# Optimization experiments

Measured on AMD Instinct MI355X. Metric: run time of the kernel, lower is better.

The kernel has to match this reference:

```python
import math
import jax
import jax.numpy as jnp
from jax import lax

D_MODEL = 1024
BATCH = 8
SEQ = 8192
DEPTH = 2

GRID_W = 64
CTX_LEN = 256
EPS = 1e-6

HY_WIDTH = 384
HY_ORDER = 2
HY_BANDS = 8
HY_FEAT = 1 + 2 * HY_BANDS
HY_FILTER_HIDDEN = 64
HY_FILTER_OUT = 2 * HY_ORDER * HY_WIDTH
HY_MIN_DECAY = -math.log(1e-2) / 1.5
HY_MAX_DECAY = -math.log(1e-2) / 0.3

S5_WIDTH = 384
S5_GROUP = 16
S5_GROUPS = S5_WIDTH // S5_GROUP
S5_STATE = 64
S5_MIN_STEP = 1e-3
S5_MAX_STEP = 1e-1

MLA_HEADS = 8
MLA_NOPE = 64
MLA_ROPE = 32
MLA_V = 64
MLA_Q_LORA = 512
MLA_KV_LORA = 256
MLA_WIDTH = MLA_HEADS * MLA_V
MLA_SCALE = (MLA_NOPE + MLA_ROPE) ** -0.5
ROPE_THETA = 10000.0
Q_BLOCK = 128

FFN_HIDDEN = 2816

N_BRANCH = 3
COL_S5 = 0
COL_KV = COL_S5 + S5_WIDTH
COL_KR = COL_KV + MLA_KV_LORA
COL_Q = COL_KR + MLA_ROPE
COL_HY = COL_Q + MLA_Q_LORA
COL_GATE = COL_HY + (HY_ORDER + 1) * HY_WIDTH
IN_WIDTH = COL_GATE + N_BRANCH * D_MODEL
CTX_SIDE_COLS = COL_Q


def rmsnorm(x, g):
    xf = x.astype(jnp.float32)
    y = xf * lax.rsqrt(jnp.mean(xf * xf, axis=-1, keepdims=True) + EPS)
    return (y * g.astype(jnp.float32)).astype(x.dtype)


def dwconv3(x, w, b):
    xp = jnp.pad(x, ((0, 0), (1, 1), (0, 0)))
    return xp[:, :-2] * w[0] + xp[:, 1:-1] * w[1] + xp[:, 2:] * w[2] + b


def hyena_filters(L, f_w1, f_b1, f_w2, f_b2, f_w3, f_freq, f_decay):
    t = jnp.arange(L, dtype=jnp.float32)[:, None]
    t_norm = t / L
    bands = jnp.arange(1, HY_BANDS + 1, dtype=jnp.float32)
    ang = (2.0 * math.pi / L) * t * bands
    feats = jnp.concatenate([t_norm, jnp.cos(ang), jnp.sin(ang)], axis=-1)
    freq = f_freq.astype(jnp.float32)
    z = jnp.sin(freq * (feats @ f_w1.astype(jnp.float32) + f_b1.astype(jnp.float32)))
    z = jnp.sin(freq * (z @ f_w2.astype(jnp.float32) + f_b2.astype(jnp.float32)))
    h = (z @ f_w3.astype(jnp.float32)) * jnp.exp(-t_norm * jnp.abs(f_decay.astype(jnp.float32)))
    h = h.reshape(L, 2, HY_ORDER, HY_WIDTH)
    h = h / jnp.sum(jnp.abs(h), axis=(0, 1), keepdims=True)
    return h[:, 0], h[:, 1]


def bidir_long_conv(u, hf, hb, bias):
    L = u.shape[1]
    C = u.shape[2]
    taps = jnp.concatenate([hf, jnp.zeros((1, C), hf.dtype), hb[:0:-1]], axis=0)
    u_f = jnp.fft.rfft(u.astype(jnp.float32), n=2 * L, axis=1)
    t_f = jnp.fft.rfft(taps, n=2 * L, axis=0)
    y = jnp.fft.irfft(u_f * t_f[None], n=2 * L, axis=1)[:, :L]
    return (y + u.astype(jnp.float32) * bias.astype(jnp.float32)).astype(u.dtype)


def hyena(p, conv_w, conv_b, hf, hb, bias):
    z = dwconv3(p, conv_w, conv_b)
    parts = jnp.split(z, HY_ORDER + 1, axis=-1)
    u = parts[0]
    for o in range(HY_ORDER):
        u = parts[o + 1] * bidir_long_conv(u, hf[:, o], hb[:, o], bias[o])
    return u


def s5_discretize(lam_re, lam_im, log_step, b_re, b_im):
    lam = lax.complex(lam_re.astype(jnp.float32), lam_im.astype(jnp.float32))
    step = jnp.exp(log_step.astype(jnp.float32))[:, None]
    a_bar = jnp.exp(lam * step)
    b_bar = ((a_bar - 1.0) / lam)[..., None] * lax.complex(b_re.astype(jnp.float32), b_im.astype(jnp.float32))
    return a_bar, b_bar


def _linear_recurrence_combine(left, right):
    a_l, b_l = left
    a_r, b_r = right
    return a_r * a_l, a_r * b_l + b_r


def s5_states(u, a_bar, b_bar, h0):
    L = u.shape[1]
    bu = jnp.einsum('blgc,gnc->blgn', u.astype(jnp.complex64), b_bar)
    if h0 is not None:
        bu = bu.at[:, 0].add(a_bar * h0)
    a = jnp.broadcast_to(a_bar, (1, L) + a_bar.shape)
    _, h = lax.associative_scan(_linear_recurrence_combine, (a, bu), axis=1)
    return h


def s5_readout(h, c_mat):
    return jnp.real(jnp.einsum('blgn,gcn->blgc', h, c_mat))


def s5_glu(y, w_glu):
    y = jax.nn.gelu(y)
    a, g = jnp.split(y @ w_glu.astype(jnp.float32), 2, axis=-1)
    return a * jax.nn.sigmoid(g)


def _flip(s, flip):
    return s[:, ::-1] if flip else s


def s5_branch(u, uc, lam_re, lam_im, log_step, b_re, b_im, c_re, c_im, d_skip, w_glu, with_ctx_out):
    B, L, _ = u.shape
    Lc = uc.shape[1]
    uf = u.astype(jnp.float32)
    ucf = uc.astype(jnp.float32)
    ug = uf.reshape(B, L, S5_GROUPS, S5_GROUP)
    ucg = ucf.reshape(B, Lc, S5_GROUPS, S5_GROUP)
    d32 = d_skip.astype(jnp.float32)
    y = d32 * uf
    yc = d32 * ucf if with_ctx_out else None
    for d in range(2):
        a_bar, b_bar = s5_discretize(lam_re[d], lam_im[d], log_step[d], b_re[d], b_im[d])
        c_mat = lax.complex(c_re[d].astype(jnp.float32), c_im[d].astype(jnp.float32))
        flip = d == 1
        hc = s5_states(_flip(ucg, flip), a_bar, b_bar, None)
        h = s5_states(_flip(ug, flip), a_bar, b_bar, hc[:, -1])
        y = y + _flip(s5_readout(h, c_mat), flip).reshape(B, L, S5_WIDTH)
        if with_ctx_out:
            yc = yc + _flip(s5_readout(hc, c_mat), flip).reshape(B, Lc, S5_WIDTH)
    out = s5_glu(y, w_glu).astype(u.dtype)
    out_c = s5_glu(yc, w_glu).astype(uc.dtype) if with_ctx_out else None
    return out, out_c


def axial_rope_tables(L):
    rows = L // GRID_W
    row = jnp.repeat(jnp.arange(rows, dtype=jnp.float32), GRID_W)
    col = jnp.tile(jnp.arange(GRID_W, dtype=jnp.float32), rows)
    n_ax = MLA_ROPE // 4
    inv = ROPE_THETA ** (-jnp.arange(n_ax, dtype=jnp.float32) / n_ax)
    ang = jnp.concatenate([row[:, None] * inv, col[:, None] * inv], axis=-1)
    return jnp.cos(ang), jnp.sin(ang)


def apply_rope(x, cos, sin):
    half = x.shape[-1] // 2
    x1 = x[..., :half].astype(jnp.float32)
    x2 = x[..., half:].astype(jnp.float32)
    c = cos[None, :, None, :]
    s = sin[None, :, None, :]
    return jnp.concatenate([x1 * c - x2 * s, x1 * s + x2 * c], axis=-1).astype(x.dtype)


def mla_keys_values(p_kv, p_kr, g_kv, w_ukv, rope):
    B, L, _ = p_kv.shape
    kv = (rmsnorm(p_kv, g_kv) @ w_ukv).reshape(B, L, MLA_HEADS, MLA_NOPE + MLA_V)
    k_nope, v = kv[..., :MLA_NOPE], kv[..., MLA_NOPE:]
    k_rope = p_kr[:, :, None, :]
    if rope is not None:
        k_rope = apply_rope(k_rope, rope[0], rope[1])
    k = jnp.concatenate([k_nope, jnp.broadcast_to(k_rope, (B, L, MLA_HEADS, MLA_ROPE))], axis=-1)
    return k, v


def mla_queries(p_q, g_q, w_uq, rope):
    B, L, _ = p_q.shape
    q = (rmsnorm(p_q, g_q) @ w_uq).reshape(B, L, MLA_HEADS, MLA_NOPE + MLA_ROPE)
    q_nope, q_rope = q[..., :MLA_NOPE], q[..., MLA_NOPE:]
    if rope is not None:
        q_rope = apply_rope(q_rope, rope[0], rope[1])
    return jnp.concatenate([q_nope, q_rope], axis=-1) * MLA_SCALE


def attention(q, k, v):
    s = jnp.einsum('bqhd,bkhd->bhqk', q, k, preferred_element_type=jnp.float32)
    p = jax.nn.softmax(s, axis=-1)
    return jnp.einsum('bhqk,bkhd->bqhd', p.astype(v.dtype), v)


def blocked_attention(q, k, v):
    B, L, H, Dk = q.shape
    nb = L // Q_BLOCK
    qb = q.reshape(B, nb, Q_BLOCK, H, Dk).transpose(1, 0, 2, 3, 4)
    ob = lax.map(lambda q_blk: attention(q_blk, k, v), qb)
    return ob.transpose(1, 0, 2, 3, 4).reshape(B, L, H, ob.shape[-1])


def merge_branches(p_gate, y_hy, y_s5, y_mla, w_br_hy, w_br_s5, w_br_mla, w_o):
    g_hy, g_s5, g_mla = jnp.split(jax.nn.sigmoid(p_gate), N_BRANCH, axis=-1)
    merged = g_hy * (y_hy @ w_br_hy) + g_s5 * (y_s5 @ w_br_s5) + g_mla * (y_mla @ w_br_mla)
    return merged @ w_o


def conv_ffn(h, w_up, conv_w, conv_b, w_down):
    a = dwconv3(h @ w_up, conv_w, conv_b)
    u, g = jnp.split(a, 2, axis=-1)
    return (jax.nn.silu(u) * g) @ w_down


def setup_inputs(seed: int = 0) -> dict:
    key = jax.random.key(seed)
    ks = iter(jax.random.split(key, 64))

    def nrm(shape, scale):
        return jax.random.normal(next(ks), shape, jnp.float32) * scale

    def gain(shape):
        return 1.0 + nrm(shape, 0.01)

    D = D_MODEL
    G, N, CG = S5_GROUPS, S5_STATE, S5_GROUP
    HID = HY_FILTER_HIDDEN
    n_idx = jnp.arange(N, dtype=jnp.float32)
    return {
        "x": nrm((BATCH, SEQ, D), 1.0),
        "c": nrm((BATCH, D), 1.0),
        "ctx": nrm((BATCH, CTX_LEN, D), 1.0),
        "c_ctx": nrm((D,), 1.0),
        "w_mod": nrm((DEPTH, D, 6 * D), 0.5 * D ** -0.5),
        "b_mod": nrm((DEPTH, 6 * D), 0.01),
        "norm1_g": gain((DEPTH, D)),
        "norm2_g": gain((DEPTH, D)),
        "w_in": nrm((DEPTH, D, IN_WIDTH), D ** -0.5),
        "hy_conv_w": nrm((DEPTH, 3, (HY_ORDER + 1) * HY_WIDTH), 3 ** -0.5),
        "hy_conv_b": nrm((DEPTH, (HY_ORDER + 1) * HY_WIDTH), 0.01),
        "hy_f_w1": nrm((DEPTH, HY_FEAT, HID), HY_FEAT ** -0.5),
        "hy_f_b1": nrm((DEPTH, HID), 0.1),
        "hy_f_w2": nrm((DEPTH, HID, HID), HID ** -0.5),
        "hy_f_b2": nrm((DEPTH, HID), 0.1),
        "hy_f_w3": nrm((DEPTH, HID, HY_FILTER_OUT), HID ** -0.5),
        "hy_f_freq": 1.0 + nrm((DEPTH, HID), 0.1),
        "hy_f_decay": jax.random.uniform(next(ks), (DEPTH, HY_FILTER_OUT), jnp.float32, HY_MIN_DECAY, HY_MAX_DECAY),
        "hy_bias": nrm((DEPTH, HY_ORDER, HY_WIDTH), 1.0),
        "s5_lam_re": -0.5 + nrm((DEPTH, 2, G, N), 0.01),
        "s5_lam_im": math.pi * n_idx + nrm((DEPTH, 2, G, N), 0.01),
# ... rest of the reference not shown
```

## Files before the change

kernel.hip:

```cpp
#include <hip/hip_runtime.h>
#include <hip/hip_cooperative_groups.h>
#include <cstdio>
namespace cg = cooperative_groups;

typedef _Float16 h16;
typedef _Float16 h16x8 __attribute__((ext_vector_type(8)));
typedef _Float16 h16x4 __attribute__((ext_vector_type(4)));
typedef float f32x4 __attribute__((ext_vector_type(4)));
typedef float f32x16 __attribute__((ext_vector_type(16)));
#define DI __device__ __forceinline__

constexpr int DM = 1024, NBATCH = 8, SEQ = 8192, CTXL = 256, TLAT = 65536, TCTX = 2048, TT = 67584;
constexpr int KEYS = SEQ + CTXL;
constexpr int NTHREADS = 256;
constexpr float EPS = 1e-6f;
constexpr float QSCALE = 0.10206207261596575f * 1.4426950408889634f;

constexpr int LD1 = 1088, LD2 = 2880;
constexpr long WT_WIN = 0, WT_WGATE = WT_WIN + 2432L * LD1, WT_UKV = WT_WGATE + 3072L * LD1, WT_UQ = WT_UKV + 1024L * 256,
               WT_GLU = WT_UQ + 1024L * 512, WT_BRHY = WT_GLU + 768L * 384, WT_BRS5 = WT_BRHY + 1024L * 384,
               WT_BRMLA = WT_BRS5 + 1024L * 384, WT_WO = WT_BRMLA + 1024L * 512, WT_UP = WT_WO + 1024L * LD1,
               WT_DOWN = WT_UP + 5632L * LD1, WT_LAYER = WT_DOWN + 1024L * LD2;
constexpr size_t al256(size_t x) { return (x + 255) / 256 * 256; }
constexpr size_t OFF_WT = 0;
// ... 494 lines not shown
#endif
  fft_fwd1(X);
}

DI float block_sum(float v, float* red) {
  v = wave_sum(v);
  __syncthreads();
  if ((tidx() & 63) == 0) red[tidx() >> 6] = v;
  __syncthreads();
  const float r = red[0] + red[1] + red[2] + red[3];
  __syncthreads();
  return r;
}
DI void item_filter(const Params& P, int layer, int oc, char* smem) {
  float2* X = reinterpret_cast<float2*>(smem); float* red = reinterpret_cast<float*>(smem + 65536);
  const int tid = tidx();
  const float* z2 = reinterpret_cast<const float*>(P.ws + OFF_Z2) + (long)layer * SEQ * 64;
  const float* w3 = P.in[I_FW3] + (long)layer * 64 * 1536; const float* dec = P.in[I_FDECAY] + layer * 1536;
  const int colf = oc, colb = 768 + oc;
  const float df = fabsf(dec[colf]), db = fabsf(dec[colb]);
  float lsum = 0.f;
#pragma unroll 2
  for (int i = 0; i < 32; ++i) {
    const int t = tid + 256 * i; const float* zr = z2 + (long)t * 64;
    float af = 0.f, ab = 0.f;
#pragma unroll 8
    for (int k = 0; k < 64; ++k) { const float z = zr[k]; af += z * w3[k * 1536 + colf]; ab += z * w3[k * 1536 + colb]; }
    const float tn = (float)t * (1.f / 8192.f);
    af *= __expf(-tn * df); ab *= __expf(-tn * db);
    lsum += fabsf(af) + fabsf(ab);
    X[t] = make_float2(af, ab);
  }
  const float nrm = block_sum(lsum, red);
  const float sc = 0.5f / 8192.f / nrm;
  float ev[32];
  float2* F = reinterpret_cast<float2*>(P.ws + OFF_FILT) + (long)oc * 2 * 8192;
#pragma unroll
  for (int i = 0; i < 32; ++i) {
    const int n = tid + 256 * i; const float lo = X[n].x; const float hi = n > 0 ? X[8192 - n].y : 0.f;
    ev[i] = (lo + hi) * sc; F[8192 + n] = make_float2((lo - hi) * sc, 0.f);
  }
  __syncthreads();
#pragma unroll
  for (int i = 0; i < 32; ++i) X[tid + 256 * i] = make_float2(ev[i], 0.f);
  __syncthreads();
  fft_fwd(X);
#pragma unroll 4
  for (int i = 0; i < 32; ++i) F[tid + 256 * i] = X[tid + 256 * i];
  __syncthreads();
#pragma unroll 4
  for (int i = 0; i < 32; ++i) { const int n = tid + 256 * i; const float d = F[8192 + n].x; const float2 w = twid(-(float)n * (1.f / 16384.f)); X[n] = make_float2(d * w.x, d * w.y); }
  __syncthreads();
  fft_fwd(X);
#pragma unroll 4
  for (int i = 0; i < 32; ++i) F[8192 + tid + 256 * i] = X[tid + 256 * i];
  __syncthreads();
}
DI void item_filter_ctx(const Params& P, int layer, int oc, char* smem) {
  float* red = reinterpret_cast<float*>(smem);
  const int t = tidx();
  const float* zr = reinterpret_cast<const float*>(P.ws + OFF_Z2C) + (long)layer * CTXL * 64 + t * 64;
  const float* w3 = P.in[I_FW3] + (long)layer * 64 * 1536; const float* dec = P.in[I_FDECAY] + layer * 1536;
  float af = 0.f, ab = 0.f;
  for (int k = 0; k < 64; ++k) { const float z = zr[k]; af += z * w3[k * 1536 + oc]; ab += z * w3[k * 1536 + 768 + oc]; }
  const float tn = (float)t * (1.f / 256.f);
  af *= __expf(-tn * fabsf(dec[oc])); ab *= __expf(-tn * fabsf(dec[768 + oc]));
  const float nrm = block_sum(fabsf(af) + fabsf(ab), red);
  float* T = reinterpret_cast<float*>(P.ws + OFF_TAPSC) + (long)oc * 512;
  T[t] = af / nrm; T[256 + t] = ab / nrm;
}

DI void phase_norm1(const Params& P, int layer, char* smem) {
  const int nfilt = 768 + (layer == 0 ? 768 : 0);
  for (int it = blockIdx.x; it < nfilt; it += gridDim.x) {
    if (it < 768) item_filter(P, layer, it, smem); else item_filter_ctx(P, layer, it - 768, smem);
  }
  normmod_rows(P, layer, 0, layer, TT, blockIdx.x, gridDim.x);
}

DI void phase_gemm_in(const Params& P, int layer, char* smem) {
  const int tid = tidx(), lane = tid & 63, wid = tid >> 6, wr = wid >> 1, wc = wid & 1, fr = lane & 15, fq = lane >> 4;
  const h16* H = reinterpret_cast<const h16*>(P.ws + OFF_H1);
  const h16* W = reinterpret_cast<const h16*>(P.ws + OFF_WT) + (long)layer * WT_LAYER + WT_WIN;
  h16* U = reinterpret_cast<h16*>(P.ws + OFF_U); h16* KV = reinterpret_cast<h16*>(P.ws + OFF_KVLAT); h16* QL = reinterpret_cast<h16*>(P.ws + OFF_QLAT);
  h16* PHY = reinterpret_cast<h16*>(P.ws + OFF_PHY); h16* PHYC = reinterpret_cast<h16*>(P.ws + OFF_PHYC); h16* Kb = reinterpret_cast<h16*>(P.ws + OFF_K);
  const float2* rope = reinterpret_cast<const float2*>(P.ws + OFF_ROPE);
  constexpr int NT = 19, MT = TT / 128;
  const TileWalk tw = tw_init(MT, NT);
  for (int tile = tw.lb; tile < tw_count(tw); tile += tw.nlb) {
    int mt, nt; tw_decode(tw, tile, mt, nt);
    f32x4 acc[4][4]; acc_zero(acc);
    gemm_kloop(acc, H + (long)mt * 128 * LD1, LD1, 0, 128, W + (long)nt * 128 * LD1, LD1, 1024, smem, opaque_tid());
    const int t0 = mt * 128; const Tok tk = tokinfo(t0);
    if (nt < 18) {
      float* Zs = reinterpret_cast<float*>(smem);
      const int t2 = tidx();
      if (nt < 9) {
        stage_acc(acc, Zs, t2);
        h16* dst; int ld, cb;
        if (nt < 3) { dst = U; ld = 384; cb = nt * 128; } else if (nt < 5) { dst = KV; ld = 256; cb = (nt - 3) * 128; } else { dst = QL; ld = 512; cb = (nt - 5) * 128; }
        copy_out_f16(Zs, dst, t0, ld, cb, t2);
      } else {
        stage_acc_t(acc, Zs, t2);
        h16* base = tk.ctx ? PHYC + (long)tk.b * 1152 * CTXL : PHY + (long)tk.b * 1152 * SEQ; const int lp = tk.ctx ? CTXL : SEQ;
        copy_out_f16(Zs, base, (nt - 9) * 128, lp, tk.pos, t2);
      }
      __syncthreads();
    } else {
      h16* R = reinterpret_cast<h16*>(smem);
      if (wc == 0) {
#pragma unroll
        for (int m = 0; m < 4; ++m)
#pragma unroll
          for (int j = 0; j < 4; ++j) {
            const int row = wr * 64 + m * 16 + fq * 4 + j; const int pos = tk.pos + row;
            float x1 = acc[m][0][j], x2 = acc[m][1][j];
            if (!tk.ctx) { const float2 cs = rope[pos * 16 + fr]; const float y1 = x1 * cs.x - x2 * cs.y, y2 = x1 * cs.y + x2 * cs.x; x1 = y1; x2 = y2; }
            R[row * 32 + fr] = (h16)x1; R[row * 32 + 16 + fr] = (h16)x2;
          }
      }
      __syncthreads();
      {
        const int t2 = tidx(); const int key0 = (tk.ctx ? SEQ : 0) + tk.pos;
#pragma unroll
        for (int it = 0; it < 2; ++it) {
          const int chunk = it * 256 + t2, row = chunk >> 2, part = chunk & 3;
          const uint4 v = *reinterpret_cast<const uint4*>(R + row * 32 + part * 8);
#pragma unroll
          for (int h = 0; h < 8; ++h) *reinterpret_cast<uint4*>(Kb + ((long)(tk.b * 8 + h) * KEYS + key0 + row) * 96 + 64 + part * 8) = v;
        }
      }
      __syncthreads();
    }
  }
}
DI void item_kv(const Params& P, int layer, int tile, char* smem) {
  const int tid = tidx(), lane = tid & 63, wid = tid >> 6, wr = wid >> 1, wc = wid & 1, fr = lane & 15, fq = lane >> 4;
  const int mt = tile >> 3, hd = tile & 7; const int t0 = mt * 128; const Tok tk = tokinfo(t0);
  const h16* A = reinterpret_cast<const h16*>(P.ws + OFF_KVLAT) + (long)t0 * 256;
  const h16* W = reinterpret_cast<const h16*>(P.ws + OFF_WT) + (long)layer * WT_LAYER + WT_UKV + (long)hd * 128 * 256;
  float* rs = reinterpret_cast<float*>(smem + 73728);
  row_rms(A, 256, 256, rs);
  f32x4 acc[4][4]; acc_zero(acc);
  gemm_kloop(acc, A, 256, 0, 128, W, 256, 256, smem, opaque_tid());
  h16* Kb = reinterpret_cast<h16*>(P.ws + OFF_K) + (long)(tk.b * 8 + hd) * KEYS * 96;
  h16* Vt = reinterpret_cast<h16*>(P.ws + OFF_VT) + (long)(tk.b * 8 + hd) * 64 * KEYS;
  const int key0 = (tk.ctx ? SEQ : 0) + tk.pos;
#pragma unroll
  for (int m = 0; m < 4; ++m) {
    const int r0 = wr * 64 + m * 16 + fq * 4;
    const float s0 = rs[r0], s1 = rs[r0 + 1], s2 = rs[r0 + 2], s3 = rs[r0 + 3];
#pragma unroll
    for (int n = 0; n < 4; ++n) {
      const int col = n * 16 + fr;
      if (wc == 0) {
        Kb[(long)(key0 + r0 + 0) * 96 + col] = (h16)(acc[m][n][0] * s0); Kb[(long)(key0 + r0 + 1) * 96 + col] = (h16)(acc[m][n][1] * s1);
        Kb[(long)(key0 + r0 + 2) * 96 + col] = (h16)(acc[m][n][2] * s2); Kb[(long)(key0 + r0 + 3) * 96 + col] = (h16)(acc[m][n][3] * s3);
      } else {
        h16x4 o; o[0] = (h16)(acc[m][n][0] * s0); o[1] = (h16)(acc[m][n][1] * s1); o[2] = (h16)(acc[m][n][2] * s2); o[3] = (h16)(acc[m][n][3] * s3);
        *reinterpret_cast<h16x4*>(Vt + (long)col * KEYS + key0 + r0) = o;
      }
    }
  }
  __syncthreads();
}
DI void item_q(const Params& P, int layer, int tile, char* smem) {
  const int tid = tidx(), lane = tid & 63, wid = tid >> 6, wr = wid >> 1, wc = wid & 1, fr = lane & 15, fq = lane >> 4;
  const int mt = tile >> 3, hd = tile & 7; const int t0 = mt * 128; const Tok tk = tokinfo(t0);
  const h16* A = reinterpret_cast<const h16*>(P.ws + OFF_QLAT) + (long)t0 * 512;
  const h16* W = reinterpret_cast<const h16*>(P.ws + OFF_WT) + (long)layer * WT_LAYER + WT_UQ + (long)hd * 128 * 512;
  float* rs = reinterpret_cast<float*>(smem + 73728);
  row_rms(A, 512, 512, rs);
  f32x4 acc[4][4]; acc_zero(acc);
  gemm_kloop(acc, A, 512, 0, 128, W, 512, 512, smem, opaque_tid());
  h16* Qb = reinterpret_cast<h16*>(P.ws + OFF_Q) + (long)(tk.b * 8 + hd) * KEYS * 96;
  const float2* rope = reinterpret_cast<const float2*>(P.ws + OFF_ROPE);
  const int q0 = (tk.ctx ? SEQ : 0) + tk.pos;
#pragma unroll
  for (int m = 0; m < 4; ++m)
#pragma unroll
    for (int j = 0; j < 4; ++j) {
      const int r = wr * 64 + m * 16 + fq * 4 + j; const float s = rs[r] * QSCALE;
      h16* qr = Qb + (long)(q0 + r) * 96;
      if (wc == 0) {
#pragma unroll
        for (int n = 0; n < 4; ++n) qr[n * 16 + fr] = (h16)(acc[m][n][j] * s);
      } else {
        float x1 = acc[m][0][j], x2 = acc[m][1][j];
        if (!tk.ctx) { const float2 cs = rope[(tk.pos + r) * 16 + fr]; const float y1 = x1 * cs.x - x2 * cs.y, y2 = x1 * cs.y + x2 * cs.x; x1 = y1; x2 = y2; }
        qr[64 + fr] = (h16)(x1 * s); qr[80 + fr] = (h16)(x2 * s);
      }
    }
  __syncthreads();
}
DI int s5_chunk_base(int b, int dir, int si) {
  if (si < 4) { const int cc = dir ? 3 - si : si; return TLAT + b * CTXL + cc * 64; }
  const int lc = dir ? 127 - (si - 4) : si - 4; return b * SEQ + lc * 64;
}
DI void s5_stage_u(const h16* __restrict__ U, int tokbase, int g, float* us) {
  const int lane = tidx() & 63;
  const h16* p = U + (long)(tokbase + lane) * 384 + g * 16;
  const h16x8 v0 = *reinterpret_cast<const h16x8*>(p), v1 = *reinterpret_cast<const h16x8*>(p + 8);
#pragma unroll
  for (int j = 0; j < 8; ++j) { us[lane * 16 + j] = (float)v0[j]; us[lane * 16 + 8 + j] = (float)v1[j]; }
}
DI void item_s5_pass1(const Params& P, int layer, int wtask, char* smem) {
  const int lane = tidx() & 63, wid = tidx() >> 6;
  float* us = reinterpret_cast<float*>(smem + wid * 12800);
  const int si = wtask % 132; int r = wtask / 132; const int g = r % 24; r /= 24; const int dir = r & 1, b = r >> 1;
  const long gi = (long)(layer * 2 + dir) * 24 + g;
  const float2 a = reinterpret_cast<const float2*>(P.ws + OFF_S5A)[gi * 64 + lane];
  const float2* Bb = reinterpret_cast<const float2*>(P.ws + OFF_S5B) + (gi * 64 + lane) * 16;
  float bre[16], bim[16];
#pragma unroll
  for (int c = 0; c < 16; ++c) { const float2 v = Bb[c]; bre[c] = v.x; bim[c] = v.y; }
  s5_stage_u(reinterpret_cast<const h16*>(P.ws + OFF_U), s5_chunk_base(b, dir, si), g, us);
  float hr = 0.f, hi = 0.f;
#pragma unroll 4
  for (int s = 0; s < 64; ++s) {
    const int tau = dir ? 63 - s : s;
    const float4* up = reinterpret_cast<const float4*>(us + tau * 16);
    float br = 0.f, bi = 0.f;
#pragma unroll
    for (int q = 0; q < 4; ++q) { const float4 u = up[q];
      br += bre[q * 4] * u.x + bre[q * 4 + 1] * u.y + bre[q * 4 + 2] * u.z + bre[q * 4 + 3] * u.w;
      bi += bim[q * 4] * u.x + bim[q * 4 + 1] * u.y + bim[q * 4 + 2] * u.z + bim[q * 4 + 3] * u.w; }
    const float nr = a.x * hr - a.y * hi + br, ni = a.x * hi + a.y * hr + bi; hr = nr; hi = ni;
  }
  reinterpret_cast<float2*>(P.ws + OFF_E)[((long)((b * 2 + dir) * 24 + g) * 132 + si) * 64 + lane] = make_float2(hr, hi);
}

DI float hy_dw(const h16* __restrict__ p, int t, int Ls, float w0, float w1, float w2, float bias) {
  const float xm_ = (float)p[max(t - 1, 0)], x0 = (float)p[t], xp_ = (float)p[min(t + 1, Ls - 1)];
  const float xm = t > 0 ? xm_ : 0.f, xp = t + 1 < Ls ? xp_ : 0.f;
  return xm * w0 + x0 * w1 + xp * w2 + bias;
}
DI void item_hyena(const Params& P, int layer, int task, char* smem) {
  float2* X = reinterpret_cast<float2*>(smem);
  const int tid = tidx(); const int pair = task / 384, c = task % 384;
  const h16* PH0 = reinterpret_cast<const h16*>(P.ws + OFF_PHY) + (long)(2 * pair) * 1152 * SEQ;
  const h16* PH1 = PH0 + (long)1152 * SEQ;
  const float* cw = P.in[I_HCW] + layer * 3 * 1152; const float* cb = P.in[I_HCB] + layer * 1152;
  const float2* F = reinterpret_cast<const float2*>(P.ws + OFF_FILT);
  float2* SCR = reinterpret_cast<float2*>(P.ws + OFF_YS5PRE) + (long)blockIdx.x * 12288;
  float2* SCR2 = SCR + 8192;
  const float vw0 = cw[c], vw1 = cw[1152 + c], vw2 = cw[2304 + c], vbb = cb[c];
  const h16* pv0 = PH0 + (long)c * SEQ; const h16* pv1 = PH1 + (long)c * SEQ;
  float2 ye[16]; int tq;
#pragma unroll 1
  for (int o = 0; o < 2; ++o) {
    const float2* Te = F + (long)(o * 384 + c) * 2 * 8192; const float2* To = Te + 8192;
    float ts = 1.f / 16384.f; asm volatile("" : "+v"(ts));
{ tq = tid; asm volatile("" : "+v"(tq)); }
    if (o == 0) {
#pragma unroll 8
      for (int i = 0; i < 32; ++i) { const int t = tq + 256 * i; const float2 v = make_float2(hy_dw(pv0, t, SEQ, vw0, vw1, vw2, vbb), hy_dw(pv1, t, SEQ, vw0, vw1, vw2, vbb)); X[t] = v; SCR[t] = v; }
    } else {
#pragma unroll 16
      for (int i = 0; i < 32; ++i) { const int t = tq + 256 * i; X[t] = SCR[t]; }
    }
    __syncthreads();
    fft_fwd(X);
{ tq = tid; asm volatile("" : "+v"(tq)); }
#pragma unroll 8
    for (int i = 0; i < 32; ++i) { const int n = tq + 256 * i; X[n] = cmul(X[n], Te[n]); }
    __syncthreads();
    fft_inv(X);
{ tq = tid; asm volatile("" : "+v"(tq)); }
#pragma unroll
    for (int i = 0; i < 16; ++i) { ye[i] = X[tq + 256 * i]; SCR2[tq + 256 * i] = X[tq + 4096 + 256 * i]; }
    __syncthreads();
{ tq = tid; asm volatile("" : "+v"(tq)); }
#pragma unroll 16
    for (int i = 0; i < 32; ++i) { const int t = tq + 256 * i; X[t] = cmul(SCR[t], twid(-(float)t * ts)); }
    __syncthreads();
    fft_fwd(X);
{ tq = tid; asm volatile("" : "+v"(tq)); }
#pragma unroll 8
    for (int i = 0; i < 32; ++i) { const int n = tq + 256 * i; X[n] = cmul(X[n], To[n]); }
    __syncthreads();
    fft_inv(X);
    asm volatile("" : "+v"(ts));
{ tq = tid; asm volatile("" : "+v"(tq)); }
#pragma unroll
    for (int i = 0; i < 16; ++i) { const int t = tq + 256 * i; const float2 yo = cmul(X[t], twid((float)t * ts)); X[t] = make_float2(ye[i].x + yo.x, ye[i].y + yo.y); }
{ tq = tid; asm volatile("" : "+v"(tq)); }
#pragma unroll 2
    for (int i = 0; i < 16; ++i) { const int t = tq + 4096 + 256 * i; const float2 yo = cmul(X[t], twid((float)t * ts)); const float2 y2 = SCR2[tq + 256 * i]; X[t] = make_float2(y2.x + yo.x, y2.y + yo.y); }
    const int gc = (o + 1) * 384 + c;
    const float w0 = cw[gc], w1 = cw[1152 + gc], w2 = cw[2304 + gc], bb = cb[gc];
    const float bias = P.in[I_HBIAS][(layer * 2 + o) * 384 + c];
    const h16* pg0 = PH0 + (long)gc * SEQ; const h16* pg1 = PH1 + (long)gc * SEQ;
    h16* Y = reinterpret_cast<h16*>(P.ws + OFF_YHY);
{ tq = tid; asm volatile("" : "+v"(tq)); }
    if (o == 0) {
#pragma unroll 8
      for (int i = 0; i < 32; ++i) {
        const int t = tq + 256 * i;
        const float2 lc = X[t];
        const float2 zz = SCR[t];
        const float gx = hy_dw(pg0, t, SEQ, w0, w1, w2, bb), gy = hy_dw(pg1, t, SEQ, w0, w1, w2, bb);
        SCR[t] = make_float2(gx * (lc.x + bias * zz.x), gy * (lc.y + bias * zz.y));
      }
    } else {
#pragma unroll 8
      for (int i = 0; i < 32; ++i) {
        const int t = tq + 256 * i;
        const float2 lc = X[t];
        const float2 zz = SCR[t];
        const float gx = hy_dw(pg0, t, SEQ, w0, w1, w2, bb), gy = hy_dw(pg1, t, SEQ, w0, w1, w2, bb);
        Y[((long)(2 * pair) * SEQ + t) * 384 + c] = (h16)(gx * (lc.x + bias * zz.x)); Y[((long)(2 * pair + 1) * SEQ + t) * 384 + c] = (h16)(gy * (lc.y + bias * zz.y));
      }
    }
    __syncthreads();
  }
}
DI void item_hyena_ctx(const Params& P, int layer, int task, char* smem) {
  float* su = reinterpret_cast<float*>(smem); float* sf = su + 256; float* sb = sf + 256;
  const int t = tidx(); const int b = task / 384, c = task % 384;
  const h16* PH = reinterpret_cast<const h16*>(P.ws + OFF_PHYC) + (long)b * 1152 * CTXL;
  const float* cw = P.in[I_HCW] + layer * 3 * 1152; const float* cb = P.in[I_HCB] + layer * 1152;
  float u = hy_dw(PH + (long)c * CTXL, t, CTXL, cw[c], cw[1152 + c], cw[2304 + c], cb[c]);
  for (int o = 0; o < 2; ++o) {
    const float* T = reinterpret_cast<const float*>(P.ws + OFF_TAPSC) + (long)(o * 384 + c) * 512;
    __syncthreads();
    su[t] = u; sf[t] = T[t]; sb[t] = T[256 + t];
    __syncthreads();
    float y = 0.f;
    for (int s = 0; s <= t; ++s) y += sf[t - s] * su[s];
    for (int s = t + 1; s < 256; ++s) y += sb[s - t] * su[s];
    const int gc = (o + 1) * 384 + c;
    const float gx = hy_dw(PH + (long)gc * CTXL, t, CTXL, cw[gc], cw[1152 + gc], cw[2304 + gc], cb[gc]);
    u = gx * (y + P.in[I_HBIAS][(layer * 2 + o) * 384 + c] * u);
  }
  reinterpret_cast<h16*>(P.ws + OFF_YHY)[((long)TLAT + b * CTXL + t) * 384 + c] = (h16)u;
  __syncthreads();
}

#ifndef PROBE_HY
#define PROBE_HY 0
#endif
#ifndef PROBE_S5
#define PROBE_S5 0
#endif
DI int first_item(int base) { const int g = (int)gridDim.x; return (((int)blockIdx.x - base) % g + g) % g; }
DI void phase_mix1(const Params& P, int layer, char* smem) {
  const int n_hy = 4 * 384, n_hyc = layer == 0 ? 8 * 384 : 0;
  const int n_kv = (TT / 128) * 8, n_q = (layer == 0 ? TT / 128 : TLAT / 128) * 8;
  const int n_s5 = (NBATCH * 2 * 24 * 132) / 4;
  const int g = gridDim.x;
#pragma unroll 1
  for (int rep = 0; rep < 1 + PROBE_HY; ++rep)
#pragma unroll 1
  for (int i = first_item(0); i < n_hy; i += g) item_hyena(P, layer, i, smem);
  asm volatile("" ::: "memory");
#pragma unroll 1
  for (int i = first_item(n_hy); i < n_kv; i += g) item_kv(P, layer, i, smem);
  asm volatile("" ::: "memory");
#pragma unroll 1
  for (int i = first_item(n_hy + n_kv); i < n_q; i += g) item_q(P, layer, i, smem);
  asm volatile("" ::: "memory");
#pragma unroll 1
  for (int rep = 0; rep < 1 + PROBE_S5; ++rep)
#pragma unroll 1
  for (int i = first_item(n_hy + n_kv + n_q); i < n_s5; i += g) { item_s5_pass1(P, layer, i * 4 + (tidx() >> 6), smem); __syncthreads(); }
  asm volatile("" ::: "memory");
#pragma unroll 1
  for (int i = first_item(n_hy + n_kv + n_q + n_s5); i < n_hyc; i += g) item_hyena_ctx(P, layer, i, smem);
}
DI int crow32(int r, int hi) { return (r & 3) + 8 * (r >> 2) + 4 * hi; }
DI void item_attn(const Params& P, int bh, int q0, int key_lo, int ntiles, char* smem) {
  const int tid = tidx(), lane = tid & 63, wid = tid >> 6, r32 = lane & 31, hi = lane >> 5;
  const h16* Qb = reinterpret_cast<const h16*>(P.ws + OFF_Q) + (long)bh * KEYS * 96;
  const h16* Kb = reinterpret_cast<const h16*>(P.ws + OFF_K) + (long)bh * KEYS * 96;
  const h16* Vt = reinterpret_cast<const h16*>(P.ws + OFF_VT) + (long)bh * 64 * KEYS;
  h16x8 qf[6];
  { const h16* qrow = Qb + (long)(q0 + wid * 32 + r32) * 96 + hi * 8;
#pragma unroll
    for (int ds = 0; ds < 6; ++ds) qf[ds] = *reinterpret_cast<const h16x8*>(qrow + ds * 16); }
  constexpr int KT_BYTES = 64 * 208, VT_BYTES = 64 * 136, BUF = KT_BYTES + VT_BYTES;
  uint4 kr[3]; uint4 vr[2];
  const int vdv0 = tid >> 3, vpart = tid & 7;
  auto gload = [&](int j) {
    const long key0 = key_lo + j * 64;
#pragma unroll
    for (int i = 0; i < 3; ++i) kr[i] = *reinterpret_cast<const uint4*>(Kb + key0 * 96 + (long)(tid + 256 * i) * 8);
#pragma unroll
    for (int i = 0; i < 2; ++i) vr[i] = *reinterpret_cast<const uint4*>(Vt + (long)(vdv0 + 32 * i) * KEYS + key0 + vpart * 8);
  };
  auto swrite = [&](int buf) {
    char* ks = smem + buf * BUF; char* vs = ks + KT_BYTES;
#pragma unroll
    for (int i = 0; i < 3; ++i) { const int c = tid + 256 * i; *reinterpret_cast<uint4*>(ks + (c / 12) * 208 + (c % 12) * 16) = kr[i]; }
#pragma unroll
    for (int i = 0; i < 2; ++i) { char* d = vs + (vdv0 + 32 * i) * 136 + vpart * 16;
      *reinterpret_cast<uint2*>(d) = make_uint2(vr[i].x, vr[i].y); *reinterpret_cast<uint2*>(d + 8) = make_uint2(vr[i].z, vr[i].w); }
  };
  f32x16 o0, o1;
#pragma unroll
  for (int r = 0; r < 16; ++r) { o0[r] = 0.f; o1[r] = 0.f; }
  float m_run = -1e30f, l_run = 0.f;
  gload(0); swrite(0); __syncthreads();
  for (int j = 0; j < ntiles; ++j) {
    if (j + 1 < ntiles) gload(j + 1);
    const char* ks = smem + (j & 1) * BUF; const char* vs = ks + KT_BYTES;
    f32x16 p0, p1;
#pragma unroll
    for (int r = 0; r < 16; ++r) { p0[r] = 0.f; p1[r] = 0.f; }
#pragma unroll
    for (int ds = 0; ds < 6; ++ds) {
      const h16x8 a0 = *reinterpret_cast<const h16x8*>(ks + r32 * 208 + (ds * 16 + hi * 8) * 2);
      const h16x8 a1 = *reinterpret_cast<const h16x8*>(ks + (32 + r32) * 208 + (ds * 16 + hi * 8) * 2);
      p0 = __builtin_amdgcn_mfma_f32_32x32x16_f16(a0, qf[ds], p0, 0, 0, 0);
      p1 = __builtin_amdgcn_mfma_f32_32x32x16_f16(a1, qf[ds], p1, 0, 0, 0);
    }
    float mx = p0[0];
#pragma unroll
    for (int r = 1; r < 16; ++r) mx = fmaxf(mx, p0[r]);
#pragma unroll
    for (int r = 0; r < 16; ++r) mx = fmaxf(mx, p1[r]);
    mx = fmaxf(mx, __shfl_xor(mx, 32));
    const float mnew = fmaxf(m_run, mx);
    const float alpha = __builtin_amdgcn_exp2f(m_run - mnew);
    m_run = mnew;
    float rsum = 0.f;
#pragma unroll
    for (int r = 0; r < 16; ++r) { p0[r] = __builtin_amdgcn_exp2f(p0[r] - mnew); rsum += p0[r]; }
#pragma unroll
    for (int r = 0; r < 16; ++r) { p1[r] = __builtin_amdgcn_exp2f(p1[r] - mnew); rsum += p1[r]; }
    l_run = l_run * alpha + rsum;
    if (__any(alpha != 1.f)) {
#pragma unroll
      for (int r = 0; r < 16; ++r) { o0[r] *= alpha; o1[r] *= alpha; }
    }
#pragma unroll
    for (int kb = 0; kb < 2; ++kb)
#pragma unroll
      for (int s = 0; s < 2; ++s) {
        h16x8 pf;
#pragma unroll
        for (int e = 0; e < 8; ++e) pf[e] = (h16)(kb ? p1[8 * s + e] : p0[8 * s + e]);
        const int koff = (32 * kb + 16 * s + 4 * hi) * 2;
        {
          const h16x4 lo = *reinterpret_cast<const h16x4*>(vs + r32 * 136 + koff), hh = *reinterpret_cast<const h16x4*>(vs + r32 * 136 + koff + 16);
          const h16x8 af = __builtin_shufflevector(lo, hh, 0, 1, 2, 3, 4, 5, 6, 7);
          o0 = __builtin_amdgcn_mfma_f32_32x32x16_f16(af, pf, o0, 0, 0, 0);
        }
        {
          const h16x4 lo = *reinterpret_cast<const h16x4*>(vs + (32 + r32) * 136 + koff), hh = *reinterpret_cast<const h16x4*>(vs + (32 + r32) * 136 + koff + 16);
          const h16x8 af = __builtin_shufflevector(lo, hh, 0, 1, 2, 3, 4, 5, 6, 7);
          o1 = __builtin_amdgcn_mfma_f32_32x32x16_f16(af, pf, o1, 0, 0, 0);
        }
      }
    if (j + 1 < ntiles) swrite((j + 1) & 1);
    __syncthreads();
  }
  const float lt = l_run + __shfl_xor(l_run, 32);
  const float inv = 1.f / lt;
  const int b = bh >> 3, hd = bh & 7; const int q = q0 + wid * 32 + r32;
  const long tok = q < SEQ ? (long)b * SEQ + q : (long)TLAT + b * CTXL + (q - SEQ);
  h16* yr = reinterpret_cast<h16*>(P.ws + OFF_YMLA) + tok * 512 + hd * 64;
#pragma unroll
  for (int g = 0; g < 4; ++g) {
    h16x4 a, c;
#pragma unroll
    for (int e = 0; e < 4; ++e) { a[e] = (h16)(o0[4 * g + e] * inv); c[e] = (h16)(o1[4 * g + e] * inv); }
    *reinterpret_cast<h16x4*>(yr + 8 * g + 4 * hi) = a;
    *reinterpret_cast<h16x4*>(yr + 32 + 8 * g + 4 * hi) = c;
  }
}
DI void item_s5_pass3(const Params& P, int layer, int b, int g, int ck, char* smem) {
  const int lane = tidx() & 63, wid = tidx() >> 6, fr = lane & 15, fq = lane >> 4;
  float* us = reinterpret_cast<float*>(smem + wid * 12800); char* Hs = smem + wid * 12800 + 4096;
  const int tokbase = ck < 4 ? TLAT + b * CTXL + ck * 64 : b * SEQ + (ck - 4) * 64;
  s5_stage_u(reinterpret_cast<const h16*>(P.ws + OFF_U), tokbase, g, us);
  __syncthreads();
  f32x4 yacc[4];
#pragma unroll
  for (int i = 0; i < 4; ++i) yacc[i] = f32x4{0.f, 0.f, 0.f, 0.f};
#pragma unroll
  for (int dir = 0; dir < 2; ++dir) {
    const long gi = (long)(layer * 2 + dir) * 24 + g;
    const float2 a = reinterpret_cast<const float2*>(P.ws + OFF_S5A)[gi * 64 + lane];
    const float2 a64 = reinterpret_cast<const float2*>(P.ws + OFF_S5A64)[gi * 64 + lane];
    const float2* Bb = reinterpret_cast<const float2*>(P.ws + OFF_S5B) + (gi * 64 + lane) * 16;
    float bre[16], bim[16];
#pragma unroll
    for (int c = 0; c < 16; ++c) { const float2 v = Bb[c]; bre[c] = v.x; bim[c] = v.y; }
    const int si = ck < 4 ? (dir ? 3 - ck : ck) : 4 + (dir ? 127 - (ck - 4) : ck - 4);
    const float2* Ep = reinterpret_cast<const float2*>(P.ws + OFF_E) + ((long)((b * 2 + dir) * 24 + g) * 132) * 64 + lane;
    float hr = 0.f, hi = 0.f;
#pragma unroll 16
    for (int i = 0; i < si; ++i) { const float2 e = Ep[(long)i * 64]; const float nr = a64.x * hr - a64.y * hi + e.x, ni = a64.x * hi + a64.y * hr + e.y; hr = nr; hi = ni; }
    const h16* Ct = reinterpret_cast<const h16*>(P.ws + OFF_S5C) + gi * 16 * 128 + fr * 128 + fq * 8;
    h16x8 cf[4];
#pragma unroll
    for (int ks = 0; ks < 4; ++ks) cf[ks] = *reinterpret_cast<const h16x8*>(Ct + ks * 32);
#pragma unroll
    for (int half = 0; half < 2; ++half) {
#pragma unroll 4
      for (int s = 0; s < 32; ++s) {
        const int step = half * 32 + s; const int tau = dir ? 63 - step : step;
        const float4* up = reinterpret_cast<const float4*>(us + tau * 16);
        float br = 0.f, bi = 0.f;
#pragma unroll
        for (int q = 0; q < 4; ++q) { const float4 u = up[q];
          br += bre[q * 4] * u.x + bre[q * 4 + 1] * u.y + bre[q * 4 + 2] * u.z + bre[q * 4 + 3] * u.w;
          bi += bim[q * 4] * u.x + bim[q * 4 + 1] * u.y + bim[q * 4 + 2] * u.z + bim[q * 4 + 3] * u.w; }
        const float nr = a.x * hr - a.y * hi + br, ni = a.x * hi + a.y * hr + bi; hr = nr; hi = ni;
        h16* hrow = reinterpret_cast<h16*>(Hs + (tau & 31) * 272);
        hrow[lane] = (h16)hr; hrow[64 + lane] = (h16)hi;
      }
      __syncthreads();
      const int tb = dir ? 1 - half : half;
#pragma unroll
      for (int sb2 = 0; sb2 < 2; ++sb2)
#pragma unroll
        for (int ks = 0; ks < 4; ++ks) {
          const h16x8 bf = *reinterpret_cast<const h16x8*>(Hs + (sb2 * 16 + fr) * 272 + (ks * 32 + fq * 8) * 2);
          yacc[tb * 2 + sb2] = __builtin_amdgcn_mfma_f32_16x16x32_f16(cf[ks], bf, yacc[tb * 2 + sb2], 0, 0, 0);
        }
      __syncthreads();
    }
  }
  const float* dsk = P.in[I_S5D] + layer * 384 + g * 16 + fq * 4;
  h16* Y = reinterpret_cast<h16*>(P.ws + OFF_YS5PRE);
#pragma unroll
  for (int sbi = 0; sbi < 4; ++sbi) {
    const int tl = sbi * 16 + fr; h16x4 o;
#pragma unroll
    for (int j = 0; j < 4; ++j) o[j] = (h16)geluf_(yacc[sbi][j] + dsk[j] * us[tl * 16 + fq * 4 + j]);
    *reinterpret_cast<h16x4*>(Y + (long)(tokbase + tl) * 384 + g * 16 + fq * 4) = o;
  }
  __syncthreads();
}
DI void phase_mix2(const Params& P, int layer, char* smem) {
  if ((gridDim.x & 7) == 0) {
    const int xcd = blockIdx.x & 7, li = blockIdx.x >> 3, nloc = gridDim.x >> 3;
    for (int k = li; k < 512; k += nloc) item_attn(P, xcd + 8 * (k >> 6), (k & 63) * 128, 0, KEYS / 64, smem);
  } else {
    for (int k = blockIdx.x; k < 4096; k += gridDim.x) item_attn(P, k >> 6, (k & 63) * 128, 0, KEYS / 64, smem);
  }
  const int n_actx = layer == 0 ? 128 : 0;
  const int nck = layer == 0 ? 132 : 128;
  const int n_s5 = NBATCH * 24 * nck / 4;
  for (int it = blockIdx.x; it < n_actx + n_s5; it += gridDim.x) {
    if (it < n_actx) { item_attn(P, it >> 1, SEQ + (it & 1) * 128, SEQ, CTXL / 64, smem); continue; }
    const int w = (it - n_actx) * 4 + (tidx() >> 6);
    const int ck = w % nck + (layer == 0 ? 0 : 4); const int r = w / nck;
    item_s5_pass3(P, layer, r / 24, r % 24, ck, smem);
  }
}
DI void phase_glu(const Params& P, int layer, char* smem) {
  const int tid = tidx(), lane = tid & 63, wid = tid >> 6, wr = wid >> 1, wc = wid & 1, fr = lane & 15, fq = lane >> 4;
  const h16* A = reinterpret_cast<const h16*>(P.ws + OFF_YS5PRE);
  const h16* W = reinterpret_cast<const h16*>(P.ws + OFF_WT) + (long)layer * WT_LAYER + WT_GLU;
  h16* Y = reinterpret_cast<h16*>(P.ws + OFF_YS5);
  const int MT = (layer == 0 ? TT : TLAT) / 128;
  const TileWalk tw = tw_init(MT, 6);
  for (int tile = tw.lb; tile < tw_count(tw); tile += tw.nlb) {
    int mt, nt; tw_decode(tw, tile, mt, nt);
    f32x4 acc[4][4]; acc_zero(acc);
    gemm_kloop(acc, A + (long)mt * 128 * 384, 384, 0, 128, W + (long)nt * 128 * 384, 384, 384, smem, opaque_tid());
#pragma unroll
    for (int m = 0; m < 4; ++m)
#pragma unroll
      for (int np = 0; np < 2; ++np)
#pragma unroll
        for (int j = 0; j < 4; ++j) {
          const int row = mt * 128 + wr * 64 + m * 16 + fq * 4 + j, col = nt * 64 + wc * 32 + np * 16 + fr;
          Y[(long)row * 384 + col] = (h16)(acc[m][2 * np][j] * sigmoidf_(acc[m][2 * np + 1][j]));
        }
  }
}
DI void phase_merge(const Params& P, int layer, char* smem) {
  const h16* H = reinterpret_cast<const h16*>(P.ws + OFF_H1);
  const h16* WL = reinterpret_cast<const h16*>(P.ws + OFF_WT) + (long)layer * WT_LAYER;
  h16* Mg = reinterpret_cast<h16*>(P.ws + OFF_MERGED);
  const int MT = (layer == 0 ? TT : TLAT) / 128;
  const TileWalk tw = tw_init(MT, 8);
  for (int tile = tw.lb; tile < tw_count(tw); tile += tw.nlb) {
    int mt, nt; tw_decode(tw, tile, mt, nt);
    h16* Tmp = reinterpret_cast<h16*>(P.ws + OFF_YS5PRE) + (long)blockIdx.x * 32768;
    h16* Run = Tmp + 16384;
#pragma unroll 1
    for (int br = 0; br < 3; ++br) {
      const h16* Ab; const h16* Wb; int Kb;
      if (br == 0) { Ab = reinterpret_cast<const h16*>(P.ws + OFF_YHY) + (long)mt * 128 * 384; Wb = WL + WT_BRHY + (long)nt * 128 * 384; Kb = 384; }
      else if (br == 1) { Ab = reinterpret_cast<const h16*>(P.ws + OFF_YS5) + (long)mt * 128 * 384; Wb = WL + WT_BRS5 + (long)nt * 128 * 384; Kb = 384; }
      else { Ab = reinterpret_cast<const h16*>(P.ws + OFF_YMLA) + (long)mt * 128 * 512; Wb = WL + WT_BRMLA + (long)nt * 128 * 512; Kb = 512; }
      {
        f32x4 acc[4][4]; acc_zero(acc);
        gemm_kloop(acc, Ab, Kb, 0, 128, Wb, Kb, Kb, smem, opaque_tid());
        const int tid = tidx();
#pragma unroll
        for (int m = 0; m < 4; ++m)
#pragma unroll
          for (int n = 0; n < 4; ++n) {
            h16x4 o; o[0] = (h16)acc[m][n][0]; o[1] = (h16)acc[m][n][1]; o[2] = (h16)acc[m][n][2]; o[3] = (h16)acc[m][n][3];
            *reinterpret_cast<h16x4*>(Tmp + ((m * 4 + n) * 256 + tid) * 4) = o;
          }
      }
      f32x4 acc[4][4]; acc_zero(acc);
      gemm_kloop(acc, H + (long)mt * 128 * LD1, LD1, 0, 128, WL + WT_WGATE + (long)(br * 1024 + nt * 128) * LD1, LD1, 1024, smem, opaque_tid());
      const int tid = tidx();
      h16x4 bv[16], rv[16];
#pragma unroll
      for (int q = 0; q < 16; ++q) bv[q] = *reinterpret_cast<const h16x4*>(Tmp + (q * 256 + tid) * 4);
      if (br > 0) {
#pragma unroll
        for (int q = 0; q < 16; ++q) rv[q] = *reinterpret_cast<const h16x4*>(Run + (q * 256 + tid) * 4);
      } else {
#pragma unroll
        for (int q = 0; q < 16; ++q) rv[q] = h16x4{(h16)0.f, (h16)0.f, (h16)0.f, (h16)0.f};
      }
#pragma unroll
      for (int m = 0; m < 4; ++m)
#pragma unroll
        for (int n = 0; n < 4; ++n)
#pragma unroll
          for (int j = 0; j < 4; ++j) acc[m][n][j] = (float)rv[m * 4 + n][j] + sigmoidf_(acc[m][n][j]) * (float)bv[m * 4 + n][j];
      if (br < 2) {
#pragma unroll
        for (int m = 0; m < 4; ++m)
#pragma unroll
          for (int n = 0; n < 4; ++n) {
            h16x4 o; o[0] = (h16)acc[m][n][0]; o[1] = (h16)acc[m][n][1]; o[2] = (h16)acc[m][n][2]; o[3] = (h16)acc[m][n][3];
            *reinterpret_cast<h16x4*>(Run + ((m * 4 + n) * 256 + tid) * 4) = o;
          }
      } else {
        float* Zs = reinterpret_cast<float*>(smem);
        stage_acc(acc, Zs, tid);
        copy_out_f16(Zs, Mg, (long)mt * 128, LD1, nt * 128, tid);
        __syncthreads();
      }
    }
  }
}
DI void phase_resid(const Params& P, int layer, int stage_src, size_t a_off, int K, long w_off, int gate_idx, char* smem) {
  const int tid = tidx(), lane = tid & 63, wid = tid >> 6, wr = wid >> 1, wc = wid & 1, fr = lane & 15, fq = lane >> 4;
  const h16* A = reinterpret_cast<const h16*>(P.ws + a_off);
  const h16* W = reinterpret_cast<const h16*>(P.ws + OFF_WT) + (long)layer * WT_LAYER + w_off;
  const float* mod = reinterpret_cast<const float*>(P.ws + OFF_MOD) + (long)layer * 9 * 6144 + gate_idx * 1024;
  const int MT = (layer == 0 ? TT : TLAT) / 128;
  const TileWalk tw = tw_init(MT, 8);
  for (int tile = tw.lb; tile < tw_count(tw); tile += tw.nlb) {
    int mt, nt; tw_decode(tw, tile, mt, nt);
    f32x4 acc[4][4]; acc_zero(acc);
    const int ld = K == 1024 ? LD1 : LD2;
    gemm_kloop(acc, A + (long)mt * 128 * ld, ld, 0, 128, W + (long)nt * 128 * ld, ld, K, smem, opaque_tid());
    const Tok tk = tokinfo(mt * 128);
    float* Zs = reinterpret_cast<float*>(smem);
    const int t2 = tidx();
    stage_acc(acc, Zs, t2);
    const int c4 = (t2 & 31) * 4;
    const float4 g4 = *reinterpret_cast<const float4*>(mod + tk.mrow * 6144 + nt * 128 + c4);
#pragma unroll 4
    for (int it = 0; it < 16; ++it) {
      const int row = it * 8 + (t2 >> 5); const int t = mt * 128 + row;
      const float4 a4 = *reinterpret_cast<const float4*>(Zs + row * 132 + c4);
      const float4 x4 = *reinterpret_cast<const float4*>(xrow_src(P, stage_src, t) + nt * 128 + c4);
      *reinterpret_cast<float4*>(xrow_dst(P, t) + nt * 128 + c4) = make_float4(x4.x + g4.x * a4.x, x4.y + g4.y * a4.y, x4.z + g4.z * a4.z, x4.w + g4.w * a4.w);
    }
    __syncthreads();
  }
}
DI void phase_ffn_up(const Params& P, int layer, char* smem) {
  const int tid = tidx(), lane = tid & 63, wid = tid >> 6, wr = wid >> 1, wc = wid & 1, fr = lane & 15, fq = lane >> 4;
  const h16* H = reinterpret_cast<const h16*>(P.ws + OFF_H2);
  const h16* W = reinterpret_cast<const h16*>(P.ws + OFF_WT) + (long)layer * WT_LAYER + WT_UP;
  h16* F = reinterpret_cast<h16*>(P.ws + OFF_F);
  const float* cw = P.in[I_FCW] + (long)layer * 3 * 5632; const float* cb = P.in[I_FCB] + (long)layer * 5632;
  float* Zs = reinterpret_cast<float*>(smem);
  const int n_mt = 8 * 66 + (layer == 0 ? 8 * 3 : 0);
  const TileWalk tw = tw_init(n_mt, 44);
  for (int tile = tw.lb; tile < tw_count(tw); tile += tw.nlb) {
    int mi, nt; tw_decode(tw, tile, mi, nt);
    int seq0, Ls, ti;
    if (mi < 528) { seq0 = (mi / 66) * SEQ; Ls = SEQ; ti = mi % 66; } else { const int u = mi - 528; seq0 = TLAT + (u / 3) * CTXL; Ls = CTXL; ti = u % 3; }
    const int p0 = ti * 126 - 1;
    const int a_lo = ti == 0 ? 1 : 0, a_hi = min(128, Ls - p0);
    const int nout = min(126, Ls - ti * 126);
    f32x4 acc[4][4]; acc_zero(acc);
    gemm_kloop(acc, H + ((long)seq0 + p0) * LD1, LD1, a_lo, a_hi, W + (long)nt * 128 * LD1, LD1, 1024, smem, opaque_tid());
#pragma unroll
    for (int m = 0; m < 4; ++m)
#pragma unroll
      for (int n = 0; n < 4; ++n)
#pragma unroll
        for (int j = 0; j < 4; ++j) Zs[(wr * 64 + m * 16 + fq * 4 + j) * 132 + wc * 64 + n * 16 + fr] = acc[m][n][j];
    __syncthreads();
    {
      const int jc = tid & 63, rg = tid >> 6;
      const int ucol = (jc >> 5) * 64 + ((jc >> 4) & 1) * 32 + (jc & 15), gcol = ucol + 16;
      const int cu = nt * 64 + jc, cg = 2816 + cu;
      const float wu0 = cw[cu], wu1 = cw[5632 + cu], wu2 = cw[2 * 5632 + cu], bu = cb[cu];
      const float wg0 = cw[cg], wg1 = cw[5632 + cg], wg2 = cw[2 * 5632 + cg], bg = cb[cg];
      for (int r = 1 + rg; r <= nout; r += 4) {
        const float au = wu0 * Zs[(r - 1) * 132 + ucol] + wu1 * Zs[r * 132 + ucol] + wu2 * Zs[(r + 1) * 132 + ucol] + bu;
        const float ag = wg0 * Zs[(r - 1) * 132 + gcol] + wg1 * Zs[r * 132 + gcol] + wg2 * Zs[(r + 1) * 132 + gcol] + bg;
        F[((long)seq0 + p0 + r) * LD2 + cu] = (h16)(siluf_(au) * ag);
      }
    }
    __syncthreads();
  }
}
DI void phase_norm2(const Params& P, int layer) { normmod_rows(P, layer, 1, 1, layer == 0 ? TT : TLAT, blockIdx.x, gridDim.x); }

constexpr int N_PHASES = 22;
#ifndef PROBE_REPEAT
// ... 148 lines not shown
```

Measured before the change: 17.52 ms.

## Coalesce K/Q stores via LDS staging and transpose Hyena output separately

The K and Q epilogues in the MLA projection items now stage scaled accumulators through shared memory and write full 16-byte rows, replacing scattered 2-byte stores. The Hyena long-conv output is written contiguously along time into the projection buffer in place, instead of strided per-channel stores into the token-major layout. A new tiled LDS transpose, run at the start of the GLU phase, rebuilds the token-major Hyena output. This trades uncoalesced global writes for an extra read/write pass and added shared-memory traffic, and it relies on the in-place overwrite of the input buffer being safe.

```diff
diff --git a/kernel.hip b/kernel.hip
--- a/kernel.hip
+++ b/kernel.hip
@@ -670,14 +670,23 @@
     const float s0 = rs[r0], s1 = rs[r0 + 1], s2 = rs[r0 + 2], s3 = rs[r0 + 3];
 #pragma unroll
     for (int n = 0; n < 4; ++n) {
-      const int col = n * 16 + fr;
-      if (wc == 0) {
-        Kb[(long)(key0 + r0 + 0) * 96 + col] = (h16)(acc[m][n][0] * s0); Kb[(long)(key0 + r0 + 1) * 96 + col] = (h16)(acc[m][n][1] * s1);
-        Kb[(long)(key0 + r0 + 2) * 96 + col] = (h16)(acc[m][n][2] * s2); Kb[(long)(key0 + r0 + 3) * 96 + col] = (h16)(acc[m][n][3] * s3);
-      } else {
-        h16x4 o; o[0] = (h16)(acc[m][n][0] * s0); o[1] = (h16)(acc[m][n][1] * s1); o[2] = (h16)(acc[m][n][2] * s2); o[3] = (h16)(acc[m][n][3] * s3);
-        *reinterpret_cast<h16x4*>(Vt + (long)col * KEYS + key0 + r0) = o;
+      acc[m][n][0] *= s0; acc[m][n][1] *= s1; acc[m][n][2] *= s2; acc[m][n][3] *= s3;
+      if (wc == 1) {
+        h16x4 o; o[0] = (h16)acc[m][n][0]; o[1] = (h16)acc[m][n][1]; o[2] = (h16)acc[m][n][2]; o[3] = (h16)acc[m][n][3];
+        *reinterpret_cast<h16x4*>(Vt + (long)(n * 16 + fr) * KEYS + key0 + r0) = o;
       }
+    }
+  }
+  {
+    float* Zs = reinterpret_cast<float*>(smem);
+    const int t2 = tidx();
+    stage_acc(acc, Zs, t2);
+#pragma unroll
+    for (int it = 0; it < 4; ++it) {
+      const int chunk = it * 256 + t2, row = chunk >> 3, c8 = (chunk & 7) * 8;
+      const float4 x0 = *reinterpret_cast<const float4*>(Zs + row * 132 + c8), x1 = *reinterpret_cast<const float4*>(Zs + row * 132 + c8 + 4);
+      h16x8 o; o[0] = (h16)x0.x; o[1] = (h16)x0.y; o[2] = (h16)x0.z; o[3] = (h16)x0.w; o[4] = (h16)x1.x; o[5] = (h16)x1.y; o[6] = (h16)x1.z; o[7] = (h16)x1.w;
+      *reinterpret_cast<h16x8*>(Kb + (long)(key0 + row) * 96 + c8) = o;
     }
   }
   __syncthreads();
@@ -699,16 +708,27 @@
 #pragma unroll
     for (int j = 0; j < 4; ++j) {
       const int r = wr * 64 + m * 16 + fq * 4 + j; const float s = rs[r] * QSCALE;
-      h16* qr = Qb + (long)(q0 + r) * 96;
       if (wc == 0) {
 #pragma unroll
-        for (int n = 0; n < 4; ++n) qr[n * 16 + fr] = (h16)(acc[m][n][j] * s);
+        for (int n = 0; n < 4; ++n) acc[m][n][j] *= s;
       } else {
         float x1 = acc[m][0][j], x2 = acc[m][1][j];
         if (!tk.ctx) { const float2 cs = rope[(tk.pos + r) * 16 + fr]; const float y1 = x1 * cs.x - x2 * cs.y, y2 = x1 * cs.y + x2 * cs.x; x1 = y1; x2 = y2; }
-        qr[64 + fr] = (h16)(x1 * s); qr[80 + fr] = (h16)(x2 * s);
+        acc[m][0][j] = x1 * s; acc[m][1][j] = x2 * s;
       }
     }
+  {
+    float* Zs = reinterpret_cast<float*>(smem);
+    const int t2 = tidx();
+    stage_acc(acc, Zs, t2);
+#pragma unroll
+    for (int it = 0; it < 6; ++it) {
+      const int chunk = it * 256 + t2, row = chunk / 12, c8 = (chunk % 12) * 8;
+      const float4 x0 = *reinterpret_cast<const float4*>(Zs + row * 132 + c8), x1 = *reinterpret_cast<const float4*>(Zs + row * 132 + c8 + 4);
+      h16x8 o; o[0] = (h16)x0.x; o[1] = (h16)x0.y; o[2] = (h16)x0.z; o[3] = (h16)x0.w; o[4] = (h16)x1.x; o[5] = (h16)x1.y; o[6] = (h16)x1.z; o[7] = (h16)x1.w;
+      *reinterpret_cast<h16x8*>(Qb + (long)(q0 + row) * 96 + c8) = o;
+    }
+  }
   __syncthreads();
 }
 DI int s5_chunk_base(int b, int dir, int si) {
@@ -809,7 +829,6 @@
     const float w0 = cw[gc], w1 = cw[1152 + gc], w2 = cw[2304 + gc], bb = cb[gc];
     const float bias = P.in[I_HBIAS][(layer * 2 + o) * 384 + c];
     const h16* pg0 = PH0 + (long)gc * SEQ; const h16* pg1 = PH1 + (long)gc * SEQ;
-    h16* Y = reinterpret_cast<h16*>(P.ws + OFF_YHY);
 { tq = tid; asm volatile("" : "+v"(tq)); }
     if (o == 0) {
 #pragma unroll 8
@@ -827,7 +846,7 @@
         const float2 lc = X[t];
         const float2 zz = SCR[t];
         const float gx = hy_dw(pg0, t, SEQ, w0, w1, w2, bb), gy = hy_dw(pg1, t, SEQ, w0, w1, w2, bb);
-        Y[((long)(2 * pair) * SEQ + t) * 384 + c] = (h16)(gx * (lc.x + bias * zz.x)); Y[((long)(2 * pair + 1) * SEQ + t) * 384 + c] = (h16)(gy * (lc.y + bias * zz.y));
+        const_cast<h16*>(pv0)[t] = (h16)(gx * (lc.x + bias * zz.x)); const_cast<h16*>(pv1)[t] = (h16)(gy * (lc.y + bias * zz.y));
       }
     }
     __syncthreads();
@@ -1069,11 +1088,38 @@
     item_s5_pass3(P, layer, r / 24, r % 24, ck, smem);
   }
 }
+DI void item_yhy_transpose(const Params& P, int item, char* smem) {
+  h16* T = reinterpret_cast<h16*>(smem);
+  const int tid = tidx();
+  const int tt = item & 127, ct = (item >> 7) % 6, b = item / (128 * 6);
+  const h16* src = reinterpret_cast<const h16*>(P.ws + OFF_PHY) + ((long)b * 1152 + ct * 64) * SEQ + tt * 64;
+  h16* dst = reinterpret_cast<h16*>(P.ws + OFF_YHY) + ((long)b * SEQ + tt * 64) * 384 + ct * 64;
+#pragma unroll
+  for (int i = 0; i < 2; ++i) {
+    const int chunk = tid + 256 * i, cr = chunk >> 3, tp = (chunk & 7) * 8;
+    const h16x8 v = *reinterpret_cast<const h16x8*>(src + (long)cr * SEQ + tp);
+#pragma unroll
+    for (int e = 0; e < 8; ++e) T[cr * 66 + tp + e] = v[e];
+  }
+  __syncthreads();
+#pragma unroll
+  for (int i = 0; i < 2; ++i) {
+    const int chunk = tid + 256 * i, tr = chunk >> 3, cp = (chunk & 7) * 8;
+    h16x8 o;
+#pragma unroll
+    for (int e = 0; e < 8; ++e) o[e] = T[(cp + e) * 66 + tr];
+    *reinterpret_cast<h16x8*>(dst + (long)tr * 384 + cp) = o;
+  }
+  __syncthreads();
+}
 DI void phase_glu(const Params& P, int layer, char* smem) {
   const int tid = tidx(), lane = tid & 63, wid = tid >> 6, wr = wid >> 1, wc = wid & 1, fr = lane & 15, fq = lane >> 4;
   const h16* A = reinterpret_cast<const h16*>(P.ws + OFF_YS5PRE);
   const h16* W = reinterpret_cast<const h16*>(P.ws + OFF_WT) + (long)layer * WT_LAYER + WT_GLU;
   h16* Y = reinterpret_cast<h16*>(P.ws + OFF_YS5);
+#pragma unroll 1
+  for (int it = blockIdx.x; it < NBATCH * 6 * 128; it += gridDim.x) item_yhy_transpose(P, it, smem);
+  asm volatile("" ::: "memory");
   const int MT = (layer == 0 ? TT : TLAT) / 128;
   const TileWalk tw = tw_init(MT, 6);
   for (int tile = tw.lb; tile < tw_count(tw); tile += tw.nlb) {
```

Measured after the change: 17.10 ms. -2.4%, faster.
